# Kernel optimization log

Measured on AMD Instinct MI355X. Metric: run time of the kernel, lower is better.

The kernel has to match this reference:

```python
import jax, jax.numpy as jnp
from jax import lax

D_MODEL = 2048
BATCH = 1
SEQ = 8192
DEPTH = 2

GRID_W = 64
CTX_LEN = 256
HEAD_DIM = 128
N_BRANCH = 4
BRANCH_W = D_MODEL // N_BRANCH
A_HEADS = BRANCH_W // HEAD_DIM
A_KV_HEADS = A_HEADS // 2
KV_W = A_KV_HEADS * HEAD_DIM
ROPE_THETA = 10000.0
ROPE_HALF = HEAD_DIM // 4
Q_BLOCK = 128
B_GROUPS = 4
B_GROUP_W = BRANCH_W // B_GROUPS
POOL_WINDOWS = (2, 4, 8, 16)
C_GROUPS = 4
C_GROUP_W = BRANCH_W // C_GROUPS
C_CHUNK = 128
D_HEADS = BRANCH_W // HEAD_DIM
NA_WIN_H = 8
NA_WIN_W = 16
FFN_HIDDEN = -(-(8 * D_MODEL) // (3 * 256)) * 256
EPS = 1e-6

A_Q0 = 0
A_K0 = A_Q0 + A_HEADS * HEAD_DIM
A_V0 = A_K0 + KV_W
A_END = A_V0 + KV_W
B0 = A_END
B_END = B0 + BRANCH_W
C_U0 = B_END
C_V0 = C_U0 + BRANCH_W
C_END = C_V0 + BRANCH_W
D_Q0 = C_END
D_K0 = D_Q0 + D_HEADS * HEAD_DIM
D_V0 = D_K0 + D_HEADS * HEAD_DIM
D_END = D_V0 + D_HEADS * HEAD_DIM
G0 = D_END
IN_COLS = G0 + N_BRANCH * D_MODEL


def _rms(x, g):
    xf = x.astype(jnp.float32)
    y = xf * lax.rsqrt(jnp.mean(xf * xf, axis=-1, keepdims=True) + EPS)
    return (y * g.astype(jnp.float32)).astype(x.dtype)


def _layernorm(x, g, b):
    xf = x.astype(jnp.float32)
    mu = jnp.mean(xf, axis=-1, keepdims=True)
    var = jnp.mean(jnp.square(xf - mu), axis=-1, keepdims=True)
    y = (xf - mu) * lax.rsqrt(var + EPS) * g.astype(jnp.float32) + b.astype(jnp.float32)
    return y.astype(x.dtype)


def _modulate(h, shift, scale):
    return h * (1.0 + scale) + shift


def _heads(a):
    return a.reshape(a.shape[:-1] + (-1, HEAD_DIM))


def _rope_tables(n):
    t = jnp.arange(n)
    row = (t // GRID_W).astype(jnp.float32)
    col = (t % GRID_W).astype(jnp.float32)
    inv = ROPE_THETA ** (-jnp.arange(ROPE_HALF, dtype=jnp.float32) / ROPE_HALF)
    ang = jnp.concatenate([row[:, None] * inv, col[:, None] * inv], axis=-1)
    return jnp.cos(ang), jnp.sin(ang)


def _apply_rope(x, cos, sin):
    b, n, h, d = x.shape
    xr = x.reshape(b, n, h, 2, 2, ROPE_HALF)
    x1, x2 = xr[..., 0, :], xr[..., 1, :]
    cs = cos.reshape(n, 2, ROPE_HALF)[None, :, None].astype(x.dtype)
    sn = sin.reshape(n, 2, ROPE_HALF)[None, :, None].astype(x.dtype)
    return jnp.stack([x1 * cs - x2 * sn, x2 * cs + x1 * sn], axis=-2).reshape(b, n, h, d)


def _block_attention(q, k, v):
    b, n, h, d = q.shape
    hkv = k.shape[2]
    g = h // hkv
    qb = q.reshape(b, n // Q_BLOCK, Q_BLOCK, hkv, g, d).transpose(1, 0, 2, 3, 4, 5)
    scale = d ** -0.5

    def one(qblk):
        s = jnp.einsum('bqkgd,bskd->bkgqs', qblk, k).astype(jnp.float32) * scale
        p = jax.nn.softmax(s, axis=-1).astype(v.dtype)
        return jnp.einsum('bkgqs,bskd->bqkgd', p, v)

    o = lax.map(one, qb)
    return o.transpose(1, 0, 2, 3, 4, 5).reshape(b, n, h * d)


def _pool_mix(p, w, scale):
    b, n, _ = p.shape
    pg = p.reshape(b, n, B_GROUPS, B_GROUP_W).astype(jnp.float32)
    cs = jnp.concatenate([jnp.zeros_like(pg[:, :1]), jnp.cumsum(pg, axis=1)], axis=1)
    t = jnp.arange(n)[:, None]
    half = jnp.array(POOL_WINDOWS, jnp.int32)[None, :] // 2
    lo = jnp.clip(t - half, 0, n)
    hi = jnp.clip(t + half, 0, n)
    gidx = jnp.arange(B_GROUPS)[None, :]
    win = cs[:, hi, gidx] - cs[:, lo, gidx]
    mean = win / (hi - lo).astype(jnp.float32)[None, :, :, None]
    dlt = (mean - pg).astype(p.dtype)
    y = jnp.einsum('bngc,gce->bnge', dlt, w).reshape(b, n, BRANCH_W)
    return y * scale


def _chunk_mlp(u, v, g, bn, ws, bs):
    b, n, _ = v.shape
    vn = _layernorm(v, g, bn).reshape(b, n // C_CHUNK, C_CHUNK, C_GROUPS, C_GROUP_W)
    mixed = jnp.einsum('gpq,bkqgc->bkpgc', ws, vn) + bs.T[None, None, :, :, None]
    return u * mixed.reshape(b, n, BRANCH_W)


def _neighbourhood_attention(q, k, v, k_ctx, v_ctx, rpb, rows):
    b, n, h, d = q.shape
    wh = min(NA_WIN_H, rows)
    qg = q.reshape(b, rows, GRID_W, h, d)
    kg = k.reshape(b, rows, GRID_W, h, d)
    vg = v.reshape(b, rows, GRID_W, h, d)
    r = jnp.arange(rows)
    r0 = jnp.clip(r - wh // 2, 0, rows - wh)
    dr_idx = r0[:, None] + jnp.arange(wh)[None, :] - r[:, None] + (NA_WIN_H - 1)
    cc = jnp.arange(GRID_W)
    c0 = jnp.clip(cc - NA_WIN_W // 2, 0, GRID_W - NA_WIN_W)
    col_idx = c0[:, None] + jnp.arange(NA_WIN_W)[None, :]
    dc_idx = col_idx - cc[:, None] + (NA_WIN_W - 1)
    rpb_cols = rpb[:, :, dc_idx]
    scale = d ** -0.5
    n_loc = wh * NA_WIN_W

    def one_row(args):
        q_row, start, dr = args
        k_rows = lax.dynamic_slice_in_dim(kg, start, wh, axis=1)
        v_rows = lax.dynamic_slice_in_dim(vg, start, wh, axis=1)
        k_win = k_rows[:, :, col_idx]
        v_win = v_rows[:, :, col_idx]
        bias = rpb_cols[:, dr].transpose(0, 2, 1, 3).astype(jnp.float32)
        s_loc = jnp.einsum('bchd,bicjhd->bhcij', q_row, k_win).astype(jnp.float32) * scale + bias
        s_ctx = jnp.einsum('bchd,blhd->bhcl', q_row, k_ctx).astype(jnp.float32) * scale
        s = jnp.concatenate([s_loc.reshape(b, h, GRID_W, n_loc), s_ctx], axis=-1)
        p = jax.nn.softmax(s, axis=-1).astype(v.dtype)
        p_loc = p[..., :n_loc].reshape(b, h, GRID_W, wh, NA_WIN_W)
        p_ctx = p[..., n_loc:]
        return (jnp.einsum('bhcij,bicjhd->bchd', p_loc, v_win)
                + jnp.einsum('bhcl,blhd->bchd', p_ctx, v_ctx))

    o = lax.map(one_row, (qg.transpose(1, 0, 2, 3, 4), r0, dr_idx))
    return o.transpose(1, 0, 2, 3, 4).reshape(b, n, h * d)


def _merge(outs, gate_logits, w_br, w_o):
    y = jnp.einsum('bnik,ikd->bnid', outs, w_br)
    gates = jax.nn.sigmoid(gate_logits.reshape(y.shape))
    return jnp.sum(gates * y, axis=2) @ w_o


def _swiglu(h, wg, wu, wd):
    return (jax.nn.silu(h @ wg) * (h @ wu)) @ wd


def setup_inputs(seed: int = 0) -> dict:
    key = jax.random.key(seed)
    ks = jax.random.split(key, 25)
    L, D = DEPTH, D_MODEL

    def nrm(k, shape, s):
        return jax.random.normal(k, shape, jnp.float32) * s

    def gain(k, shape):
        return 1.0 + 0.02 * jax.random.normal(k, shape, jnp.float32)

    return {
        'x': nrm(ks[0], (BATCH, SEQ, D), 1.0),
        'c': nrm(ks[1], (BATCH, D), 1.0),
        'ctx': nrm(ks[2], (BATCH, CTX_LEN, D), 1.0),
        'c_ctx': nrm(ks[3], (D,), 1.0),
        'ada_w': nrm(ks[4], (L, D, 6 * D), 0.5 * D ** -0.5),
        'ada_b': nrm(ks[5], (L, 6 * D), 0.01),
        'norm_pre_mix': gain(ks[6], (L, D)),
        'norm_post_mix': gain(ks[7], (L, D)),
        'norm_pre_ffn': gain(ks[8], (L, D)),
        'norm_post_ffn': gain(ks[9], (L, D)),
        'w_in': nrm(ks[10], (L, D, IN_COLS), D ** -0.5),
        'a_q_norm': gain(ks[11], (L, HEAD_DIM)),
        'a_k_norm': gain(ks[12], (L, HEAD_DIM)),
        'b_w': nrm(ks[13], (L, B_GROUPS, B_GROUP_W, B_GROUP_W), B_GROUP_W ** -0.5),
        'b_scale': gain(ks[14], (L, BRANCH_W)),
        'c_norm_g': gain(ks[15], (L, BRANCH_W)),
        'c_norm_b': nrm(ks[16], (L, BRANCH_W), 0.02),
        'c_ws': nrm(ks[17], (L, C_GROUPS, C_CHUNK, C_CHUNK), C_CHUNK ** -0.5),
        'c_bs': gain(ks[18], (L, C_GROUPS, C_CHUNK)),
        'd_rpb': nrm(ks[19], (L, D_HEADS, 2 * NA_WIN_H - 1, 2 * NA_WIN_W - 1), 0.1),
        'w_br': nrm(ks[20], (L, N_BRANCH, BRANCH_W, D), BRANCH_W ** -0.5),
        'w_o': nrm(ks[21], (L, D, D), D ** -0.5),
        'w_gate': nrm(ks[22], (L, D, FFN_HIDDEN), D ** -0.5),
        'w_up': nrm(ks[23], (L, D, FFN_HIDDEN), D ** -0.5),
        'w_down': nrm(ks[24], (L, FFN_HIDDEN, D), FFN_HIDDEN ** -0.5),
    }


def reference(x, c, ctx, c_ctx, ada_w, ada_b, norm_pre_mix, norm_post_mix, norm_pre_ffn,
              norm_post_ffn, w_in, a_q_norm, a_k_norm, b_w, b_scale, c_norm_g, c_norm_b,
              c_ws, c_bs, d_rpb, w_br, w_o, w_gate, w_up, w_down):
    n = x.shape[1]
    rows = n // GRID_W
    cos, sin = _rope_tables(n)
    xl, xc = x, ctx
    for layer in range(DEPTH):
        last = layer == DEPTH - 1
        w = w_in[layer]
        mod_l = (jax.nn.silu(c) @ ada_w[layer] + ada_b[layer])[:, None, :]
        mod_c = (jax.nn.silu(c_ctx) @ ada_w[layer] + ada_b[layer])[None, None, :]
        sh_l, sc_l, g_l, shf_l, scf_l, gf_l = jnp.split(mod_l, 6, axis=-1)
        sh_c, sc_c, g_c, shf_c, scf_c, gf_c = jnp.split(mod_c, 6, axis=-1)

        hl = _modulate(_rms(xl, norm_pre_mix[layer]), sh_l, sc_l)
        hc = _modulate(_rms(xc, norm_pre_mix[layer]), sh_c, sc_c)

        if last:
            pc_a = hc @ w[:, A_K0:A_END]
            pc_d = hc @ w[:, D_K0:D_END]
        else:
            pc = hc @ w
            pc_a = pc[..., A_K0:A_END]
            pc_d = pc[..., D_K0:D_END]
        ka_c = _rms(_heads(pc_a[..., :KV_W]), a_k_norm[layer])
        va_c = _heads(pc_a[..., KV_W:])
        kd_c = _heads(pc_d[..., :BRANCH_W])
        vd_c = _heads(pc_d[..., BRANCH_W:])

        pl = hl @ w
        qa = _apply_rope(_rms(_heads(pl[..., A_Q0:A_K0]), a_q_norm[layer]), cos, sin)
        ka = _apply_rope(_rms(_heads(pl[..., A_K0:A_V0]), a_k_norm[layer]), cos, sin)
        va = _heads(pl[..., A_V0:A_END])
# ... rest of the reference not shown
```

## Files before the change

kernel.hip:

```cpp
#include <hip/hip_runtime.h>
#include <hip/hip_cooperative_groups.h>
#include <cstdio>
#include <cstdint>
namespace cg = cooperative_groups;

#ifndef MK_COOP
#define MK_COOP 1
#endif

typedef unsigned short bf16_t;
typedef short bf16x8 __attribute__((ext_vector_type(8)));
typedef float f32x4 __attribute__((ext_vector_type(4)));
typedef unsigned u32x4 __attribute__((ext_vector_type(4)));
typedef unsigned u32x2 __attribute__((ext_vector_type(2)));

constexpr int DM = 2048, SEQ = 8192, CTXL = 256, MR = SEQ + CTXL, NIN = 12288, FF = 5632, HD = 128, GW = 64;
constexpr int A_Q0 = 0, A_K0 = 512, A_V0 = 768, B0 = 1024, C_U0 = 1536, C_V0 = 2048, D_Q0 = 2560, D_K0 = 3072, D_V0 = 3584, G0 = 4096;
constexpr float EPS = 1e-6f;
constexpr int NTHR = 512, NWAVE = 8;
constexpr int LDS_BYTES = 147456;

enum { I_X = 0, I_C, I_CTX, I_CCTX, I_ADAW, I_ADAB, I_NPRE_MIX, I_NPOST_MIX, I_NPRE_FFN, I_NPOST_FFN, I_WIN, I_AQN, I_AKN, I_BW, I_BSCALE,
       I_CNG, I_CNB, I_CWS, I_CBS, I_RPB, I_WBR, I_WO, I_WG, I_WU, I_WD, N_IN };

// ... 39 lines not shown
        int wgid = (int)L; { const int q = nwg / NXCD, r = nwg % NXCD, xcd = wgid % NXCD, off = wgid / NXCD; wgid = (xcd < r ? xcd * (q + 1) : r * (q + 1) + (xcd - r) * q) + off; }
        const int nig = WGM * nN, gid = wgid / nig, fm = gid * WGM, gsz = (nM - fm) < WGM ? (nM - fm) : WGM;
        u.pm = fm + ((wgid % nig) % gsz); u.pn = (wgid % nig) / gsz; return true;
    }
    __device__ __forceinline__ void a_ready(const Unit&) const {}
    __device__ __forceinline__ void done(const Unit&) const {}
};
struct MergeOrder {
    StaticOrder base;
    __device__ bool next(int i, Unit& u) const { Unit t; if (!base.next(i >> 2, t)) return false; const int pass = i & 3; u.pm = pass * 33 + t.pm; u.pn = pass * 8 + t.pn; return true; }
    __device__ __forceinline__ void a_ready(const Unit&) const {}
    __device__ __forceinline__ void done(const Unit&) const {}
};

struct EpiIn {
    static constexpr bool PERM = true, AFTER_DRAIN = false;
    bf16_t* PL;
    __device__ __forceinline__ void operator()(const f32x4 (&acc)[2][2][4][2], const Unit& u, int wr, int wc, int fr, int fq) const {
        const bool gate = u.pn >= (G0 / 256);
#pragma unroll
        for (int ai = 0; ai < 2; ++ai)
#pragma unroll
            for (int m = 0; m < 4; ++m) {
                const int row = u.pm * 256 + ai * 128 + wr * 64 + m * 16 + fr;
#pragma unroll
                for (int bj = 0; bj < 2; ++bj) {
                    const int col = u.pn * 256 + bj * 128 + wc * 32 + 8 * fq;
                    f32x4 v0 = acc[ai][bj][m][0], v1 = acc[ai][bj][m][1];
                    if (gate) {
#pragma unroll
                        for (int e = 0; e < 4; ++e) { v0[e] = sigmoidf_(v0[e]); v1[e] = sigmoidf_(v1[e]); }
                    }
                    u32x4 w; w.x = pk2(v0[0], v0[1]); w.y = pk2(v0[2], v0[3]); w.z = pk2(v1[0], v1[1]); w.w = pk2(v1[2], v1[3]);
                    *(u32x4*)(PL + (size_t)row * NIN + col) = w;
                }
            }
    }
};
struct EpiScale {
    static constexpr bool PERM = true, AFTER_DRAIN = false;
    bf16_t* O; int ldc; const float* scale;
    __device__ __forceinline__ void operator()(const f32x4 (&acc)[2][2][4][2], const Unit& u, int wr, int wc, int fr, int fq) const {
#pragma unroll
        for (int bj = 0; bj < 2; ++bj) {
            const int col = u.pn * 256 + bj * 128 + wc * 32 + 8 * fq;
            const f32x4 s0 = *(const f32x4*)(scale + col), s1 = *(const f32x4*)(scale + col + 4);
#pragma unroll
            for (int ai = 0; ai < 2; ++ai)
#pragma unroll
                for (int m = 0; m < 4; ++m) {
                    const int row = u.pm * 256 + ai * 128 + wr * 64 + m * 16 + fr;
                    const f32x4 v0 = acc[ai][bj][m][0] * s0, v1 = acc[ai][bj][m][1] * s1;
                    u32x4 w; w.x = pk2(v0[0], v0[1]); w.y = pk2(v0[2], v0[3]); w.z = pk2(v1[0], v1[1]); w.w = pk2(v1[2], v1[3]);
                    *(u32x4*)(O + (size_t)row * ldc + col) = w;
                }
        }
    }
};
struct EpiMerge {
    static constexpr bool PERM = true, AFTER_DRAIN = false;
    const bf16_t* PL; float* MRG; bf16_t* MRGB;
    __device__ __forceinline__ void operator()(const f32x4 (&acc)[2][2][4][2], const Unit& u, int wr, int wc, int fr, int fq) const {
        const int pass = u.pm / 33, pm = u.pm - pass * 33, pn = u.pn & 7;
#pragma unroll
        for (int ai = 0; ai < 2; ++ai)
#pragma unroll
            for (int m = 0; m < 4; ++m) {
                const int row = pm * 256 + ai * 128 + wr * 64 + m * 16 + fr;
#pragma unroll
                for (int bj = 0; bj < 2; ++bj) {
                    const int col = pn * 256 + bj * 128 + wc * 32 + 8 * fq;
                    const u32x4 gw = *(const u32x4*)(PL + (size_t)row * NIN + G0 + pass * DM + col);
                    f32x4 v0 = acc[ai][bj][m][0], v1 = acc[ai][bj][m][1];
                    v0[0] *= bflo(gw.x); v0[1] *= bfhi(gw.x); v0[2] *= bflo(gw.y); v0[3] *= bfhi(gw.y);
                    v1[0] *= bflo(gw.z); v1[1] *= bfhi(gw.z); v1[2] *= bflo(gw.w); v1[3] *= bfhi(gw.w);
                    float* mp = MRG + (size_t)row * DM + col;
                    if (pass > 0) { v0 += *(const f32x4*)mp; v1 += *(const f32x4*)(mp + 4); }
                    if (pass < 3) { *(f32x4*)mp = v0; *(f32x4*)(mp + 4) = v1; }
                    else { u32x4 w; w.x = pk2(v0[0], v0[1]); w.y = pk2(v0[2], v0[3]); w.z = pk2(v1[0], v1[1]); w.w = pk2(v1[2], v1[3]);
                           *(u32x4*)(MRGB + (size_t)row * DM + col) = w; }
                }
            }
    }
};
struct EpiF32 {
    static constexpr bool PERM = true, AFTER_DRAIN = false;
    float* Y; int ldc;
    __device__ __forceinline__ void operator()(const f32x4 (&acc)[2][2][4][2], const Unit& u, int wr, int wc, int fr, int fq) const {
#pragma unroll
        for (int ai = 0; ai < 2; ++ai)
#pragma unroll
            for (int m = 0; m < 4; ++m) {
                const int row = u.pm * 256 + ai * 128 + wr * 64 + m * 16 + fr;
#pragma unroll
                for (int bj = 0; bj < 2; ++bj) {
                    const int col = u.pn * 256 + bj * 128 + wc * 32 + 8 * fq;
                    float* yp = Y + (size_t)row * ldc + col;
                    *(f32x4*)yp = acc[ai][bj][m][0]; *(f32x4*)(yp + 4) = acc[ai][bj][m][1];
                }
            }
    }
};
struct EpiSwiglu {
    static constexpr bool PERM = true, AFTER_DRAIN = false;
    bf16_t* H;
    __device__ __forceinline__ void operator()(const f32x4 (&acc)[2][2][4][2], const Unit& u, int wr, int wc, int fr, int fq) const {
#pragma unroll
        for (int ai = 0; ai < 2; ++ai)
#pragma unroll
            for (int m = 0; m < 4; ++m) {
                const int row = u.pm * 256 + ai * 128 + wr * 64 + m * 16 + fr;
                const int col = u.pn * 128 + wc * 32 + 8 * fq;
                f32x4 h0, h1;
#pragma unroll
                for (int e = 0; e < 4; ++e) { h0[e] = siluf_(acc[ai][0][m][0][e]) * acc[ai][1][m][0][e]; h1[e] = siluf_(acc[ai][0][m][1][e]) * acc[ai][1][m][1][e]; }
                u32x4 w; w.x = pk2(h0[0], h0[1]); w.y = pk2(h0[2], h0[3]); w.z = pk2(h1[0], h1[1]); w.w = pk2(h1[2], h1[3]);
                *(u32x4*)(H + (size_t)row * FF + col) = w;
            }
    }
// ... 48 lines not shown
        if (wr == 1) PG8_BAR;
        PG8_WAIT_V(2); PG8_BAR;
        PG8_STAGE(PG8_SB(1, 0), cB + kstep, voffB); PG8_STAGE(PG8_SA(1, 0), cA + kstep, voffA); PG8_STAGE(PG8_SB(1, 1), cB + hstepB + kstep, voffB);
        PG8_WAIT_V(6); PG8_BAR;
    } else {
        PG8_STAGE(PG8_SB(0, 0), cB, voffB); PG8_STAGE(PG8_SA(0, 0), cA, voffA); PG8_STAGE(PG8_SB(0, 1), cB + hstepB, voffB); PG8_STAGE(PG8_SA(0, 1), cA + hstepA, voffA);
        if (wr == 1) PG8_BAR;
        PG8_WAIT_V(4); PG8_BAR;
        PG8_STAGE(PG8_SB(1, 0), cB + kstep, voffB); PG8_STAGE(PG8_SA(1, 0), cA + kstep, voffA); PG8_STAGE(PG8_SB(1, 1), cB + hstepB + kstep, voffB);
        PG8_WAIT_V(6); PG8_BAR;
    }
    for (;;) {
        const bool has_next = S.next(ui + 1, nxt);
        const char* nA = has_next ? (const char*)g.A + (size_t)nxt.pm * tstepA : cA; const char* nB = has_next ? (const char*)g.Bt + (size_t)nxt.pn * tstepB : cB;
        for (int t = 0; t < nt; t += 2) {
            const bool last = (t == nt - 2);
            const char* a1 = cA + (size_t)(t + 1) * kstep;
            const char* a2 = last ? nA : cA + (size_t)(t + 2) * kstep; const char* b2 = last ? nB : cB + (size_t)(t + 2) * kstep;
            const char* a3 = a2 + kstep; const char* b3 = b2 + kstep;
            if (last && has_next) S.a_ready(nxt);
            if constexpr (SP2) {
            PG8_LDB(B0, 0, 0); PG8_LDB(B1, 0, 1); PG8_SCHED; PG8_LDA(At, 0, 0); PG8_STAGE(PG8_SA(1, 1), a1 + hstepA, voffA);
            PG8_WAIT_V(8); PG8_WAIT_L(0); PG8_BAR; PG8_MMA(0, 0, At, B0); PG8_MMA(0, 1, At, B1); PG8_BAR; PG8_SCHED;
            PG8_LDA(At, 0, 1); PG8_STAGE(PG8_SB(0, 0), b2, voffB); PG8_STAGE(PG8_SB(0, 1), b2 + hstepB, voffB); PG8_STAGE(PG8_SA(0, 0), a2, voffA);
            PG8_WAIT_V(8); PG8_WAIT_L(0); PG8_BAR; PG8_MMA(1, 0, At, B0); PG8_MMA(1, 1, At, B1); PG8_BAR; PG8_SCHED;
            PG8_LDB(B0, 1, 0); PG8_LDB(B1, 1, 1); PG8_SCHED; PG8_LDA(At, 1, 0); PG8_STAGE(PG8_SA(0, 1), a2 + hstepA, voffA);
            PG8_WAIT_V(8); PG8_WAIT_L(0); PG8_BAR; PG8_MMA(0, 0, At, B0); PG8_MMA(0, 1, At, B1); PG8_BAR; PG8_SCHED;
            PG8_LDA(At, 1, 1); PG8_STAGE(PG8_SB(1, 0), b3, voffB); PG8_STAGE(PG8_SB(1, 1), b3 + hstepB, voffB); PG8_STAGE(PG8_SA(1, 0), a3, voffA);
            PG8_WAIT_V(8); PG8_WAIT_L(0); PG8_BAR; PG8_MMA(1, 0, At, B0); PG8_MMA(1, 1, At, B1); PG8_BAR; PG8_SCHED;
            } else {
// ... 61 lines not shown
        *(u32x4*)(dst + (size_t)(drow0 + n) * dld + dk0 + 8 * c) = o;
    }
    __builtin_amdgcn_s_waitcnt(0); asm volatile("" ::: "memory");
}

__device__ __forceinline__ void convert_layer(const Args& a, unsigned char* lds, int l, int widx, int nw) {
    const int tid = otid(), wave = tid >> 6, lane = tid & 63;
    float* scr = (float*)(lds + wave * 16640);
    constexpr int I_IN = 32 * 192, I_BR = 4 * 8 * 32, I_O = 32 * 32, I_G = 32 * 88, I_D = 88 * 32, I_B = 16;
    constexpr int PLI = I_IN + I_BR + I_O + 2 * I_G + I_D + I_B;
    unsigned char* wb = a.ws + WS_W + (size_t)l * WPL;
    for (int it = widx; it < PLI; it += nw) {
        int r = it;
        if (r < I_IN) { const int kb = r / 192, nb = r % 192; tr_item(a.in[I_WIN] + (size_t)l * DM * NIN, NIN, kb * 64, nb * 64, (bf16_t*)(wb + W_IN), DM, nb * 64, kb * 64, scr, lane); continue; } r -= I_IN;
        if (r < I_BR) { const int i = r >> 8, rr = r & 255, kb = rr >> 5, nb = rr & 31;
            tr_item(a.in[I_WBR] + (size_t)(l * 4 + i) * 512 * DM, DM, kb * 64, nb * 64, (bf16_t*)(wb + W_BR) + (size_t)i * DM * 512, 512, nb * 64, kb * 64, scr, lane); continue; } r -= I_BR;
        if (r < I_O) { const int kb = r >> 5, nb = r & 31; tr_item(a.in[I_WO] + (size_t)l * DM * DM, DM, kb * 64, nb * 64, (bf16_t*)(wb + W_O), DM, nb * 64, kb * 64, scr, lane); continue; } r -= I_O;
        if (r < I_G) { const int kb = r / 88, nb = r % 88, n0 = nb * 64; tr_item(a.in[I_WG] + (size_t)l * DM * FF, FF, kb * 64, n0, (bf16_t*)(wb + W_GU), DM, (n0 >> 7) * 256 + (n0 & 127), kb * 64, scr, lane); continue; } r -= I_G;
        if (r < I_G) { const int kb = r / 88, nb = r % 88, n0 = nb * 64; tr_item(a.in[I_WU] + (size_t)l * DM * FF, FF, kb * 64, n0, (bf16_t*)(wb + W_GU), DM, (n0 >> 7) * 256 + 128 + (n0 & 127), kb * 64, scr, lane); continue; } r -= I_G;
        if (r < I_D) { const int kb = r >> 5, nb = r & 31; tr_item(a.in[I_WD] + (size_t)l * FF * DM, DM, kb * 64, nb * 64, (bf16_t*)(wb + W_D), FF, nb * 64, kb * 64, scr, lane); continue; } r -= I_D;
        { const int g = r >> 2, kb = (r >> 1) & 1, nb = r & 1;
          tr_item(a.in[I_BW] + (size_t)(l * 4 + g) * 128 * 128, 128, kb * 64, nb * 64, (bf16_t*)(wb + W_B), 512, g * 128 + nb * 64, g * 128 + kb * 64, scr, lane); }
    }
}
__device__ __forceinline__ void phase_prologue(const Args& a, unsigned char* lds, int vcu, int G) {
    const int tid = otid(), wave = tid >> 6;
    convert_layer(a, lds, 0, vcu * NWAVE + wave, G * NWAVE);
    for (int i = vcu * NTHR + tid; i < 2 * 32768; i += G * NTHR) {
        const int l = i >> 15, j = i & 32767, n = j >> 6, kc = j & 63;
        if ((n >> 7) != (kc >> 4)) *(u32x4*)((bf16_t*)(a.ws + WS_W + (size_t)l * WPL + W_B) + (size_t)n * 512 + kc * 8) = (u32x4){0u, 0u, 0u, 0u};
    }
// ... 79 lines not shown
    const int lo = max(t - half, 0), hi = min(t + half, n);
    float s[8];
#pragma unroll
    for (int e = 0; e < 8; ++e) s[e] = 0.f;
    for (int r = lo; r < hi; ++r) { const u32x4 w = *(const u32x4*)(PL + (size_t)(base + r) * NIN + B0 + lane * 8);
        s[0] += bflo(w.x); s[1] += bfhi(w.x); s[2] += bflo(w.y); s[3] += bfhi(w.y); s[4] += bflo(w.z); s[5] += bfhi(w.z); s[6] += bflo(w.w); s[7] += bfhi(w.w); }
    const float inv = 1.f / (float)(hi - lo);
    const u32x4 w = *(const u32x4*)(PL + (size_t)row * NIN + B0 + lane * 8);
    u32x4 o; o.x = pk2(s[0] * inv - bflo(w.x), s[1] * inv - bfhi(w.x)); o.y = pk2(s[2] * inv - bflo(w.y), s[3] * inv - bfhi(w.y));
    o.z = pk2(s[4] * inv - bflo(w.z), s[5] * inv - bfhi(w.z)); o.w = pk2(s[6] * inv - bflo(w.w), s[7] * inv - bfhi(w.w));
    *(u32x4*)(DLT + (size_t)row * 512 + lane * 8) = o;
}
constexpr int CP = 136;
__device__ __forceinline__ void cmix_unit(const Args& a, int layer, int unit, unsigned char* lds) {
    const int tid = otid(), wave = tid >> 6, lane = tid & 63, chunk = unit >> 2, g = unit & 3;
    const bf16_t* PL = (const bf16_t*)(a.ws + WS_PL); bf16_t* OUT = (bf16_t*)(a.ws + WS_OUTS) + (size_t)2 * MR * 512;
    bf16_t* vT = (bf16_t*)lds;
    bf16_t* wsL = (bf16_t*)(lds + 128 * CP * 2);
    float* st = (float*)(lds + 2 * 128 * CP * 2);
    const int t0 = chunk * 128;
    for (int i = 0; i < 16; ++i) {
        const int q = wave * 16 + i;
        const u32x4 w = *(const u32x4*)(PL + (size_t)(t0 + q) * NIN + C_V0 + lane * 8);
        float x[8] = {bflo(w.x), bfhi(w.x), bflo(w.y), bfhi(w.y), bflo(w.z), bfhi(w.z), bflo(w.w), bfhi(w.w)};
        float s = 0.f;
#pragma unroll
        for (int e = 0; e < 8; ++e) s += x[e];
        const float mean = wave_sum(s) * (1.f / 512.f); float q2 = 0.f;
#pragma unroll
        for (int e = 0; e < 8; ++e) { const float d = x[e] - mean; q2 += d * d; }
        const float rstd = 1.0f / sqrtf(wave_sum(q2) * (1.f / 512.f) + EPS);
// ... 15 lines not shown
    }
    __syncthreads();
    {
        const int fr = lane & 15, fq = lane >> 4;
        f32x4 acc[8];
#pragma unroll
        for (int nb = 0; nb < 8; ++nb) acc[nb] = (f32x4){0.f, 0.f, 0.f, 0.f};
#pragma unroll
        for (int ks = 0; ks < 4; ++ks) {
            const bf16x8 wf = *(const bf16x8*)(wsL + (wave * 16 + fr) * CP + ks * 32 + fq * 8);
#pragma unroll
            for (int nb = 0; nb < 8; ++nb) { const bf16x8 vf = *(const bf16x8*)(vT + (nb * 16 + fr) * CP + ks * 32 + fq * 8);
                acc[nb] = __builtin_amdgcn_mfma_f32_16x16x32_bf16(vf, wf, acc[nb], 0, 0, 0); }
        }
        const int p = wave * 16 + fr; const float bs = a.in[I_CBS][(layer * 4 + g) * 128 + p];
        const bf16_t* up = PL + (size_t)(t0 + p) * NIN + C_U0 + g * 128; bf16_t* op = OUT + (size_t)(t0 + p) * 512 + g * 128;
#pragma unroll
        for (int nb = 0; nb < 8; ++nb) { const int c = nb * 16 + 4 * fq; const u32x2 uw = *(const u32x2*)(up + c);
            u32x2 o; o.x = pk2((acc[nb][0] + bs) * bflo(uw.x), (acc[nb][1] + bs) * bfhi(uw.x)); o.y = pk2((acc[nb][2] + bs) * bflo(uw.y), (acc[nb][3] + bs) * bfhi(uw.y));
            *(u32x2*)(op + c) = o; }
    }
    __syncthreads();
}

template <int MODE>
__device__ __forceinline__ void attn_simple_item(const bf16_t* PL, int qcol, int kcol, int vcol, bf16_t* O, int qrow, int h, int kvh, int kbeg, int kend, const float* rpb, int lane) {
    constexpr float C = 0.088388347648318440f * 1.4426950408889634f;
    const int part = lane & 3;
    float q[32], o[32];
    { const bf16_t* qp = PL + (size_t)qrow * NIN + qcol + h * HD + part * 32;
#pragma unroll
// ... 176 lines not shown
    pv_d0(o, vb0 + SHM_V, pa0, pa1, pa2, pa3); partialSM(pA0, pA1, m_reg, mnA, alA);
    __syncthreads(); SWAIT(); SWRITE(1, SO);
    RESC(alA); __syncthreads();
  }
  SBAR(); qkt(pB0, pB1, K_lds + SHM_K, qr, r32, hi); HOOK(pB0, pB1, NT - 1);
  finishSM(pA0, pA1, alA, l_reg, pa0, pa1, pa2, pa3); SBAR();
  pv_d0(o, vb0, pa0, pa1, pa2, pa3); partialSM(pB0, pB1, m_reg, mnB, alB);
  __syncthreads(); RESC(alB);
  finishSM(pB0, pB1, alB, l_reg, pa0, pa1, pa2, pa3); SBAR();
  pv_d0(o, vb0 + SHM_V, pa0, pa1, pa2, pa3);
  if (hi == 0) li_l[r32] = l_reg; asm volatile("s_waitcnt lgkmcnt(0)" ::: "memory");
  float rli[16];
#pragma unroll
  for (int r = 0; r < 16; ++r) rli[r] = __builtin_amdgcn_rcpf(li_l[crow(r, hi)]);
  if (DIRECT) {
    bf16_t* Ow = Obf + (size_t)(wid * 32) * 512;
#pragma unroll
    for (int r = 0; r < 16; ++r) { const int orow = crow(r, hi);
#pragma unroll
      for (int d0 = 0; d0 < 4; ++d0) Ow[(size_t)orow * 512 + d0 * 32 + r32] = (bf16_t)f2bf(o[d0][r] * rli[r]); }
  } else {
    float* Ow = Opart + (size_t)(wid * 32) * 512;
#pragma unroll
    for (int r = 0; r < 16; ++r) { const int orow = crow(r, hi);
#pragma unroll
      for (int d0 = 0; d0 < 4; ++d0) Ow[(size_t)orow * 512 + d0 * 32 + r32] = o[d0][r] * rli[r]; }
    if (hi == 0) LSE[(size_t)(wid * 32 + r32) * 4] = m_reg * (SCALE * 1.4426950408889634f) + log2f(l_reg);
  }
  __syncthreads();
#undef KROW
#undef SLOAD
#undef SWRITE
#undef SWAIT
#undef RESC
#undef HOOK
// ... 24 lines not shown
    if (j + 1 < NT) SLOAD(j + 1);
    f32x16 p0, p1; float mn, al; bf16x8 pa0, pa1, pa2, pa3;
    qkt(p0, p1, K_lds, qr, r32, hi);
    if (j >= n0) na_hook(p0, p1, R0 + j - n0, qgr, qgc, hi, rpbh);
    partialSM(p0, p1, m_reg, mn, al);
    if (__any(al < 1.f)) { if (hi == 0) al_l[r32] = al; asm volatile("s_waitcnt lgkmcnt(0)" ::: "memory");
#pragma unroll
      for (int d = 0; d < 4; ++d)
#pragma unroll
        for (int r = 0; r < 16; ++r) o[d][r] *= al_l[crow(r, hi)]; }
    finishSM(p0, p1, al, l_reg, pa0, pa1, pa2, pa3); SBAR();
    pv_d0(o, vb0, pa0, pa1, pa2, pa3);
    __syncthreads();
  }
  if (hi == 0) li_l[r32] = l_reg; asm volatile("s_waitcnt lgkmcnt(0)" ::: "memory");
  bf16_t* Ow = Obf + (size_t)(wid * 32) * 512;
#pragma unroll
  for (int r = 0; r < 16; ++r) { const int orow = crow(r, hi); const float rl = __builtin_amdgcn_rcpf(li_l[orow]);
#pragma unroll
    for (int d0 = 0; d0 < 4; ++d0) Ow[(size_t)orow * 512 + d0 * 32 + r32] = (bf16_t)f2bf(o[d0][r] * rl); }
  __syncthreads();
#undef KROW
#undef SLOAD
}
}

__device__ __forceinline__ void phase_small(const Args& a, unsigned char* lds, int vcu, int G, int layer, bool last) {
    const int tid = otid(), wave = tid >> 6, lane = tid & 63;
    const int gw = vcu * NWAVE + wave, NGW = G * NWAVE;
    const int nrows = last ? SEQ : MR;
    for (int row = gw; row < MR; row += NGW) qk_prep_row(a, layer, row, lane);
    for (int row = gw; row < nrows; row += NGW) dlt_row(a, row, lane);
    const int nunits = (nrows / 128) * 4;
    for (int u = G - 1 - vcu; u < nunits; u += G) cmix_unit(a, layer, u, lds);
    const bf16_t* PL = (const bf16_t*)(a.ws + WS_PL); bf16_t* OD = (bf16_t*)(a.ws + WS_OUTS) + (size_t)3 * MR * 512;
    const float* rpb = a.in[I_RPB] + layer * 4 * 15 * 31;
    const int nu = 128 + (last ? 0 : 4);
    for (int u = vcu; u < nu; u += G) {
        if (u < 128) { const int h = u & 3, i = u >> 2, R0 = min(max(4 * i - 4, 0), 120);
            att::attn_unit_na(PL, i * 256, D_Q0 + h * HD, D_K0 + h * HD, D_V0 + h * HD, R0, rpb + h * 465, OD + (size_t)(i * 256) * 512 + h * HD, (char*)lds); }
        else { const int h = u - 128;
            att::attn_unit<0, true>(PL, SEQ, D_Q0 + h * HD, D_K0 + h * HD, D_V0 + h * HD, 4, SEQ, 4, 0, nullptr, OD + (size_t)SEQ * 512 + h * HD, nullptr, nullptr, (char*)lds); }
    }
}
constexpr size_t OPART_LSE = (size_t)2 * SEQ * 512 * 4;
__device__ __forceinline__ void phase_attn_a(const Args& a, unsigned char* lds, int vcu, int G, bool last) {
    const bf16_t* PL = (const bf16_t*)(a.ws + WS_PL); bf16_t* OA = (bf16_t*)(a.ws + WS_OUTS);
    float* Opart = (float*)(a.ws + WS_MRG); float* LSE = (float*)(a.ws + WS_MRG + OPART_LSE);
    const int nu = 256 + (last ? 0 : 4);
    for (int u = vcu; u < nu; u += G) {
        if (u < 256) { const int half = u >> 7, h = (u >> 5) & 3, qb = u & 31, kvh = h >> 1;
            att::attn_unit<0, false>(PL, qb * 256, A_Q0 + h * HD, A_K0 + kvh * HD, A_V0 + kvh * HD, 66, half * 4224, 66, 0, nullptr, nullptr,
                                     Opart + ((size_t)half * SEQ + qb * 256) * 512 + h * HD, LSE + ((size_t)half * SEQ + qb * 256) * 4 + h, (char*)lds); }
        else { const int h = u - 256, kvh = h >> 1;
            att::attn_unit<0, true>(PL, SEQ, A_Q0 + h * HD, A_K0 + kvh * HD, A_V0 + kvh * HD, 4, SEQ, 4, 0, nullptr, OA + (size_t)SEQ * 512 + h * HD, nullptr, nullptr, (char*)lds); }
    }
}
__device__ __forceinline__ void phase_combine_a(const Args& a, int vcu, int G) {
    const int tid = otid(), wave = tid >> 6, lane = tid & 63;
    const int gw = vcu * NWAVE + wave, NGW = G * NWAVE;
    const float* Opart = (const float*)(a.ws + WS_MRG); const float* LSE = (const float*)(a.ws + WS_MRG + OPART_LSE); bf16_t* OA = (bf16_t*)(a.ws + WS_OUTS);
    for (int row = gw; row < SEQ; row += NGW) {
        const float l0 = LSE[(size_t)row * 4 + (lane >> 4)], l1 = LSE[((size_t)SEQ + row) * 4 + (lane >> 4)];
        const float mx = fmaxf(l0, l1), w0 = exp2f(l0 - mx), w1 = exp2f(l1 - mx), inv = 1.f / (w0 + w1), c0 = w0 * inv, c1 = w1 * inv;
        const float* p0 = Opart + (size_t)row * 512 + lane * 8; const float* p1 = p0 + (size_t)SEQ * 512;
        const f32x4 a0 = *(const f32x4*)p0, a1 = *(const f32x4*)(p0 + 4), b0 = *(const f32x4*)p1, b1 = *(const f32x4*)(p1 + 4);
        const f32x4 r0 = a0 * c0 + b0 * c1, r1 = a1 * c0 + b1 * c1;
        u32x4 w; w.x = pk2(r0[0], r0[1]); w.y = pk2(r0[2], r0[3]); w.z = pk2(r1[0], r1[1]); w.w = pk2(r1[2], r1[3]);
        *(u32x4*)(OA + (size_t)row * 512 + lane * 8) = w;
    }
}

constexpr int NPHASE = 22;
__global__ void __launch_bounds__(NTHR, 2) fwd(Args a) {
    extern __shared__ __attribute__((aligned(16))) unsigned char lds[];
    const int G = gridDim.x, bx = blockIdx.x;
    const int vcu = (G % 8 == 0) ? (bx % 8) * (G / 8) + bx / 8 : bx;
    unsigned char* ws = a.ws;
    const float* MOD = (const float*)(ws + WS_CTL + CTL_MOD);
#if MK_COOP
    cg::grid_group grid = cg::this_grid();
#define SEAM(p) do { if (lo <= (p) && (p) + 1 < hi) grid.sync(); } while (0)
#else
#define SEAM(p) do { } while (0)
// ... 7 lines not shown
    if (IN(1)) { phase_rows<0>(a, vcu, G, MR, nullptr, nullptr, 0, a.in[I_NPRE_MIX], MOD, 0); } SEAM(1);
    {
        constexpr int l = 0; constexpr bool last = (l == 1); const int pb = 2 + l * 10;
        unsigned char* wb = ws + WS_W + (size_t)l * WPL;
        const float* modl = MOD + (size_t)l * 2 * NIN;
        const int Mrows = last ? SEQ : MR;
        if (IN(pb + 0)) {
            Gemm g{(const bf16_t*)(ws + WS_XN), (const bf16_t*)(wb + W_IN), DM, DM, DM}; StaticOrder S; S.init(MR, NIN, G, bx);
            EpiIn E{(bf16_t*)(ws + WS_PL)}; gemm_phase((PG8_LAS unsigned char*)lds, g, S, E);
        } SEAM(pb + 0);
        if (IN(pb + 1)) { phase_small(a, lds, vcu, G, l, last); } SEAM(pb + 1);
        if (IN(pb + 2)) { phase_attn_a(a, lds, vcu, G, last); } SEAM(pb + 2);
        if (IN(pb + 3)) {
            phase_combine_a(a, vcu, G);
            Gemm g{(const bf16_t*)(ws + WS_DLT), (const bf16_t*)(wb + W_B), 512, 512, 512}; StaticOrder S; S.init(Mrows, 512, G, bx);
            EpiScale E{(bf16_t*)(ws + WS_OUTS) + (size_t)1 * MR * 512, 512, a.in[I_BSCALE] + l * 512}; gemm_phase((PG8_LAS unsigned char*)lds, g, S, E);
        } SEAM(pb + 3);
        if (IN(pb + 4)) {
            Gemm g{(const bf16_t*)(ws + WS_OUTS), (const bf16_t*)(wb + W_BR), 512, 512, 512}; MergeOrder S; S.base.init(Mrows, DM, G, bx);
            EpiMerge E{(const bf16_t*)(ws + WS_PL), (float*)(ws + WS_MRG), (bf16_t*)(ws + WS_MRGB)}; gemm_phase((PG8_LAS unsigned char*)lds, g, S, E);
        } SEAM(pb + 4);
        if (IN(pb + 5)) {
            Gemm g{(const bf16_t*)(ws + WS_MRGB), (const bf16_t*)(wb + W_O), DM, DM, DM}; StaticOrder S; S.init(Mrows, DM, G, bx);
            EpiF32 E{(float*)(ws + WS_MRG), DM}; gemm_phase((PG8_LAS unsigned char*)lds, g, S, E);
        } SEAM(pb + 5);
        if (IN(pb + 6)) { phase_rows<1>(a, vcu, G, Mrows, a.in[I_NPOST_MIX] + l * DM, modl, 2, a.in[I_NPRE_FFN] + l * DM, modl, 3); } SEAM(pb + 6);
        if (IN(pb + 7)) {
            Gemm g{(const bf16_t*)(ws + WS_XN), (const bf16_t*)(wb + W_GU), DM, DM, DM}; StaticOrder S; S.init(Mrows, 2 * FF, G, bx);
            EpiSwiglu E{(bf16_t*)(ws + WS_H)}; gemm_phase((PG8_LAS unsigned char*)lds, g, S, E);
        } SEAM(pb + 7);
        if (IN(pb + 8)) {
            Gemm g{(const bf16_t*)(ws + WS_H), (const bf16_t*)(wb + W_D), FF, FF, FF}; StaticOrder S; S.init(Mrows, DM, G, bx);
            EpiF32 E{(float*)(ws + WS_MRG), DM}; gemm_phase((PG8_LAS unsigned char*)lds, g, S, E);
            if (bx >= 8) convert_layer(a, lds, 1, (bx - 8) * NWAVE + (otid() >> 6), (G - 8) * NWAVE);
        } SEAM(pb + 8);
// ... 5 lines not shown
        }
    {
        constexpr int l = 1; constexpr bool last = (l == 1); const int pb = 2 + l * 10;
        unsigned char* wb = ws + WS_W + (size_t)l * WPL;
        const float* modl = MOD + (size_t)l * 2 * NIN;
        const int Mrows = last ? SEQ : MR;
        if (IN(pb + 0)) {
            Gemm g{(const bf16_t*)(ws + WS_XN), (const bf16_t*)(wb + W_IN), DM, DM, DM}; StaticOrder S; S.init(MR, NIN, G, bx);
            EpiIn E{(bf16_t*)(ws + WS_PL)}; gemm_phase((PG8_LAS unsigned char*)lds, g, S, E);
        } SEAM(pb + 0);
        if (IN(pb + 1)) { phase_small(a, lds, vcu, G, l, last); } SEAM(pb + 1);
        if (IN(pb + 2)) { phase_attn_a(a, lds, vcu, G, last); } SEAM(pb + 2);
        if (IN(pb + 3)) {
            phase_combine_a(a, vcu, G);
            Gemm g{(const bf16_t*)(ws + WS_DLT), (const bf16_t*)(wb + W_B), 512, 512, 512}; StaticOrder S; S.init(Mrows, 512, G, bx);
            EpiScale E{(bf16_t*)(ws + WS_OUTS) + (size_t)1 * MR * 512, 512, a.in[I_BSCALE] + l * 512}; gemm_phase((PG8_LAS unsigned char*)lds, g, S, E);
        } SEAM(pb + 3);
        if (IN(pb + 4)) {
            Gemm g{(const bf16_t*)(ws + WS_OUTS), (const bf16_t*)(wb + W_BR), 512, 512, 512}; MergeOrder S; S.base.init(Mrows, DM, G, bx);
            EpiMerge E{(const bf16_t*)(ws + WS_PL), (float*)(ws + WS_MRG), (bf16_t*)(ws + WS_MRGB)}; gemm_phase((PG8_LAS unsigned char*)lds, g, S, E);
        } SEAM(pb + 4);
        if (IN(pb + 5)) {
            Gemm g{(const bf16_t*)(ws + WS_MRGB), (const bf16_t*)(wb + W_O), DM, DM, DM}; StaticOrder S; S.init(Mrows, DM, G, bx);
            EpiF32 E{(float*)(ws + WS_MRG), DM}; gemm_phase((PG8_LAS unsigned char*)lds, g, S, E);
        } SEAM(pb + 5);
        if (IN(pb + 6)) { phase_rows<1>(a, vcu, G, Mrows, a.in[I_NPOST_MIX] + l * DM, modl, 2, a.in[I_NPRE_FFN] + l * DM, modl, 3); } SEAM(pb + 6);
        if (IN(pb + 7)) {
            Gemm g{(const bf16_t*)(ws + WS_XN), (const bf16_t*)(wb + W_GU), DM, DM, DM}; StaticOrder S; S.init(Mrows, 2 * FF, G, bx);
            EpiSwiglu E{(bf16_t*)(ws + WS_H)}; gemm_phase((PG8_LAS unsigned char*)lds, g, S, E);
        } SEAM(pb + 7);
        if (IN(pb + 8)) {
            Gemm g{(const bf16_t*)(ws + WS_H), (const bf16_t*)(wb + W_D), FF, FF, FF}; StaticOrder S; S.init(Mrows, DM, G, bx);
            EpiF32 E{(float*)(ws + WS_MRG), DM}; gemm_phase((PG8_LAS unsigned char*)lds, g, S, E);
        } SEAM(pb + 8);
        if (IN(pb + 9)) {
// ... 40 lines not shown
```

Before: 3.761 ms.

## Fuse four branch projections into one K=2048 GEMM with in-loop gate rescaling

The branch outputs are now laid out interleaved in one row-major buffer of width DM, and the four per-branch 512x2048 projection weights are concatenated along K. The merge runs as a single GEMM with K=2048 instead of four passes that read and write a float32 accumulator. Per-branch sigmoid gates are applied by rescaling the accumulator at each branch boundary: multiply by the previous gate, divide by the next one. This removes the fp32 read-modify-write traffic and the extra passes, but the divide-by-gate trick risks precision loss when gates are near zero, and the hook adds a vmcnt(0) wait mid-loop.

```diff
diff --git a/kernel.hip b/kernel.hip
--- a/kernel.hip
+++ b/kernel.hip
@@ -77,7 +77,7 @@
 };
 
 struct EpiIn {
-    static constexpr bool PERM = true, AFTER_DRAIN = false;
+    static constexpr bool PERM = true, AFTER_DRAIN = false, KHOOK = false;
     bf16_t* PL;
     __device__ __forceinline__ void operator()(const f32x4 (&acc)[2][2][4][2], const Unit& u, int wr, int wc, int fr, int fq) const {
         const bool gate = u.pn >= (G0 / 256);
@@ -101,7 +101,7 @@
     }
 };
 struct EpiScale {
-    static constexpr bool PERM = true, AFTER_DRAIN = false;
+    static constexpr bool PERM = true, AFTER_DRAIN = false, KHOOK = false;
     bf16_t* O; int ldc; const float* scale;
     __device__ __forceinline__ void operator()(const f32x4 (&acc)[2][2][4][2], const Unit& u, int wr, int wc, int fr, int fq) const {
 #pragma unroll
@@ -121,33 +121,49 @@
     }
 };
 struct EpiMerge {
-    static constexpr bool PERM = true, AFTER_DRAIN = false;
-    const bf16_t* PL; float* MRG; bf16_t* MRGB;
+    static constexpr bool PERM = true, AFTER_DRAIN = false, KHOOK = true;
+    const bf16_t* PL; bf16_t* MRGB;
+    __device__ __forceinline__ void khook(f32x4 (&acc)[2][2][4][2], const Unit& u, int s, int wr, int wc, int fr, int fq) const {
+#pragma unroll
+        for (int ai = 0; ai < 2; ++ai)
+#pragma unroll
+            for (int m = 0; m < 4; ++m) {
+                const int row = u.pm * 256 + ai * 128 + wr * 64 + m * 16 + fr;
+#pragma unroll
+                for (int bj = 0; bj < 2; ++bj) {
+                    const int col = u.pn * 256 + bj * 128 + wc * 32 + 8 * fq;
+                    const bf16_t* gp = PL + (size_t)row * NIN + G0 + (s - 1) * DM + col;
+                    const u32x4 ga = *(const u32x4*)gp, gb = *(const u32x4*)(gp + DM);
+                    f32x4& v0 = acc[ai][bj][m][0]; f32x4& v1 = acc[ai][bj][m][1];
+                    v0[0] *= bflo(ga.x) * __builtin_amdgcn_rcpf(fmaxf(bflo(gb.x), 1e-30f)); v0[1] *= bfhi(ga.x) * __builtin_amdgcn_rcpf(fmaxf(bfhi(gb.x), 1e-30f));
+                    v0[2] *= bflo(ga.y) * __builtin_amdgcn_rcpf(fmaxf(bflo(gb.y), 1e-30f)); v0[3] *= bfhi(ga.y) * __builtin_amdgcn_rcpf(fmaxf(bfhi(gb.y), 1e-30f));
+                    v1[0] *= bflo(ga.z) * __builtin_amdgcn_rcpf(fmaxf(bflo(gb.z), 1e-30f)); v1[1] *= bfhi(ga.z) * __builtin_amdgcn_rcpf(fmaxf(bfhi(gb.z), 1e-30f));
+                    v1[2] *= bflo(ga.w) * __builtin_amdgcn_rcpf(fmaxf(bflo(gb.w), 1e-30f)); v1[3] *= bfhi(ga.w) * __builtin_amdgcn_rcpf(fmaxf(bfhi(gb.w), 1e-30f));
+                }
+            }
+        asm volatile("s_waitcnt vmcnt(0)" ::: "memory");
+    }
     __device__ __forceinline__ void operator()(const f32x4 (&acc)[2][2][4][2], const Unit& u, int wr, int wc, int fr, int fq) const {
-        const int pass = u.pm / 33, pm = u.pm - pass * 33, pn = u.pn & 7;
 #pragma unroll
         for (int ai = 0; ai < 2; ++ai)
 #pragma unroll
             for (int m = 0; m < 4; ++m) {
-                const int row = pm * 256 + ai * 128 + wr * 64 + m * 16 + fr;
+                const int row = u.pm * 256 + ai * 128 + wr * 64 + m * 16 + fr;
 #pragma unroll
                 for (int bj = 0; bj < 2; ++bj) {
-                    const int col = pn * 256 + bj * 128 + wc * 32 + 8 * fq;
-                    const u32x4 gw = *(const u32x4*)(PL + (size_t)row * NIN + G0 + pass * DM + col);
+                    const int col = u.pn * 256 + bj * 128 + wc * 32 + 8 * fq;
+                    const u32x4 gw = *(const u32x4*)(PL + (size_t)row * NIN + G0 + 3 * DM + col);
                     f32x4 v0 = acc[ai][bj][m][0], v1 = acc[ai][bj][m][1];
                     v0[0] *= bflo(gw.x); v0[1] *= bfhi(gw.x); v0[2] *= bflo(gw.y); v0[3] *= bfhi(gw.y);
                     v1[0] *= bflo(gw.z); v1[1] *= bfhi(gw.z); v1[2] *= bflo(gw.w); v1[3] *= bfhi(gw.w);
-                    float* mp = MRG + (size_t)row * DM + col;
-                    if (pass > 0) { v0 += *(const f32x4*)mp; v1 += *(const f32x4*)(mp + 4); }
-                    if (pass < 3) { *(f32x4*)mp = v0; *(f32x4*)(mp + 4) = v1; }
-                    else { u32x4 w; w.x = pk2(v0[0], v0[1]); w.y = pk2(v0[2], v0[3]); w.z = pk2(v1[0], v1[1]); w.w = pk2(v1[2], v1[3]);
-                           *(u32x4*)(MRGB + (size_t)row * DM + col) = w; }
+                    u32x4 w; w.x = pk2(v0[0], v0[1]); w.y = pk2(v0[2], v0[3]); w.z = pk2(v1[0], v1[1]); w.w = pk2(v1[2], v1[3]);
+                    *(u32x4*)(MRGB + (size_t)row * DM + col) = w;
                 }
             }
     }
 };
 struct EpiF32 {
-    static constexpr bool PERM = true, AFTER_DRAIN = false;
+    static constexpr bool PERM = true, AFTER_DRAIN = false, KHOOK = false;
     float* Y; int ldc;
     __device__ __forceinline__ void operator()(const f32x4 (&acc)[2][2][4][2], const Unit& u, int wr, int wc, int fr, int fq) const {
 #pragma unroll
@@ -165,7 +181,7 @@
     }
 };
 struct EpiSwiglu {
-    static constexpr bool PERM = true, AFTER_DRAIN = false;
+    static constexpr bool PERM = true, AFTER_DRAIN = false, KHOOK = false;
     bf16_t* H;
     __device__ __forceinline__ void operator()(const f32x4 (&acc)[2][2][4][2], const Unit& u, int wr, int wc, int fr, int fq) const {
 #pragma unroll
@@ -244,6 +260,7 @@
         const bool has_next = S.next(ui + 1, nxt);
         const char* nA = has_next ? (const char*)g.A + (size_t)nxt.pm * tstepA : cA; const char* nB = has_next ? (const char*)g.Bt + (size_t)nxt.pn * tstepB : cB;
         for (int t = 0; t < nt; t += 2) {
+            if constexpr (Epi::KHOOK) { if (t > 0 && (t & 7) == 0) E.khook(acc, cur, t >> 3, wr, wc, fr, fq); }
             const bool last = (t == nt - 2);
             const char* a1 = cA + (size_t)(t + 1) * kstep;
             const char* a2 = last ? nA : cA + (size_t)(t + 2) * kstep; const char* b2 = last ? nB : cB + (size_t)(t + 2) * kstep;
@@ -335,7 +352,7 @@
         int r = it;
         if (r < I_IN) { const int kb = r / 192, nb = r % 192; tr_item(a.in[I_WIN] + (size_t)l * DM * NIN, NIN, kb * 64, nb * 64, (bf16_t*)(wb + W_IN), DM, nb * 64, kb * 64, scr, lane); continue; } r -= I_IN;
         if (r < I_BR) { const int i = r >> 8, rr = r & 255, kb = rr >> 5, nb = rr & 31;
-            tr_item(a.in[I_WBR] + (size_t)(l * 4 + i) * 512 * DM, DM, kb * 64, nb * 64, (bf16_t*)(wb + W_BR) + (size_t)i * DM * 512, 512, nb * 64, kb * 64, scr, lane); continue; } r -= I_BR;
+            tr_item(a.in[I_WBR] + (size_t)(l * 4 + i) * 512 * DM, DM, kb * 64, nb * 64, (bf16_t*)(wb + W_BR), DM, nb * 64, i * 512 + kb * 64, scr, lane); continue; } r -= I_BR;
         if (r < I_O) { const int kb = r >> 5, nb = r & 31; tr_item(a.in[I_WO] + (size_t)l * DM * DM, DM, kb * 64, nb * 64, (bf16_t*)(wb + W_O), DM, nb * 64, kb * 64, scr, lane); continue; } r -= I_O;
         if (r < I_G) { const int kb = r / 88, nb = r % 88, n0 = nb * 64; tr_item(a.in[I_WG] + (size_t)l * DM * FF, FF, kb * 64, n0, (bf16_t*)(wb + W_GU), DM, (n0 >> 7) * 256 + (n0 & 127), kb * 64, scr, lane); continue; } r -= I_G;
         if (r < I_G) { const int kb = r / 88, nb = r % 88, n0 = nb * 64; tr_item(a.in[I_WU] + (size_t)l * DM * FF, FF, kb * 64, n0, (bf16_t*)(wb + W_GU), DM, (n0 >> 7) * 256 + 128 + (n0 & 127), kb * 64, scr, lane); continue; } r -= I_G;
@@ -445,7 +462,7 @@
 constexpr int CP = 136;
 __device__ __forceinline__ void cmix_unit(const Args& a, int layer, int unit, unsigned char* lds) {
     const int tid = otid(), wave = tid >> 6, lane = tid & 63, chunk = unit >> 2, g = unit & 3;
-    const bf16_t* PL = (const bf16_t*)(a.ws + WS_PL); bf16_t* OUT = (bf16_t*)(a.ws + WS_OUTS) + (size_t)2 * MR * 512;
+    const bf16_t* PL = (const bf16_t*)(a.ws + WS_PL); bf16_t* OUT = (bf16_t*)(a.ws + WS_OUTS) + 2 * 512;
     bf16_t* vT = (bf16_t*)lds;
     bf16_t* wsL = (bf16_t*)(lds + 128 * CP * 2);
     float* st = (float*)(lds + 2 * 128 * CP * 2);
@@ -491,7 +508,7 @@
                 acc[nb] = __builtin_amdgcn_mfma_f32_16x16x32_bf16(vf, wf, acc[nb], 0, 0, 0); }
         }
         const int p = wave * 16 + fr; const float bs = a.in[I_CBS][(layer * 4 + g) * 128 + p];
-        const bf16_t* up = PL + (size_t)(t0 + p) * NIN + C_U0 + g * 128; bf16_t* op = OUT + (size_t)(t0 + p) * 512 + g * 128;
+        const bf16_t* up = PL + (size_t)(t0 + p) * NIN + C_U0 + g * 128; bf16_t* op = OUT + (size_t)(t0 + p) * DM + g * 128;
 #pragma unroll
         for (int nb = 0; nb < 8; ++nb) { const int c = nb * 16 + 4 * fq; const u32x2 uw = *(const u32x2*)(up + c);
             u32x2 o; o.x = pk2((acc[nb][0] + bs) * bflo(uw.x), (acc[nb][1] + bs) * bfhi(uw.x)); o.y = pk2((acc[nb][2] + bs) * bflo(uw.y), (acc[nb][3] + bs) * bfhi(uw.y));
@@ -698,11 +715,11 @@
 #pragma unroll
   for (int r = 0; r < 16; ++r) rli[r] = __builtin_amdgcn_rcpf(li_l[crow(r, hi)]);
   if (DIRECT) {
-    bf16_t* Ow = Obf + (size_t)(wid * 32) * 512;
+    bf16_t* Ow = Obf + (size_t)(wid * 32) * DM;
 #pragma unroll
     for (int r = 0; r < 16; ++r) { const int orow = crow(r, hi);
 #pragma unroll
-      for (int d0 = 0; d0 < 4; ++d0) Ow[(size_t)orow * 512 + d0 * 32 + r32] = (bf16_t)f2bf(o[d0][r] * rli[r]); }
+      for (int d0 = 0; d0 < 4; ++d0) Ow[(size_t)orow * DM + d0 * 32 + r32] = (bf16_t)f2bf(o[d0][r] * rli[r]); }
   } else {
     float* Ow = Opart + (size_t)(wid * 32) * 512;
 #pragma unroll
@@ -757,11 +774,11 @@
     __syncthreads();
   }
   if (hi == 0) li_l[r32] = l_reg; asm volatile("s_waitcnt lgkmcnt(0)" ::: "memory");
-  bf16_t* Ow = Obf + (size_t)(wid * 32) * 512;
+  bf16_t* Ow = Obf + (size_t)(wid * 32) * DM;
 #pragma unroll
   for (int r = 0; r < 16; ++r) { const int orow = crow(r, hi); const float rl = __builtin_amdgcn_rcpf(li_l[orow]);
 #pragma unroll
-    for (int d0 = 0; d0 < 4; ++d0) Ow[(size_t)orow * 512 + d0 * 32 + r32] = (bf16_t)f2bf(o[d0][r] * rl); }
+    for (int d0 = 0; d0 < 4; ++d0) Ow[(size_t)orow * DM + d0 * 32 + r32] = (bf16_t)f2bf(o[d0][r] * rl); }
   __syncthreads();
 #undef KROW
 #undef SLOAD
@@ -776,14 +793,14 @@
     for (int row = gw; row < nrows; row += NGW) dlt_row(a, row, lane);
     const int nunits = (nrows / 128) * 4;
     for (int u = G - 1 - vcu; u < nunits; u += G) cmix_unit(a, layer, u, lds);
-    const bf16_t* PL = (const bf16_t*)(a.ws + WS_PL); bf16_t* OD = (bf16_t*)(a.ws + WS_OUTS) + (size_t)3 * MR * 512;
+    const bf16_t* PL = (const bf16_t*)(a.ws + WS_PL); bf16_t* OD = (bf16_t*)(a.ws + WS_OUTS) + 3 * 512;
     const float* rpb = a.in[I_RPB] + layer * 4 * 15 * 31;
     const int nu = 128 + (last ? 0 : 4);
     for (int u = vcu; u < nu; u += G) {
         if (u < 128) { const int h = u & 3, i = u >> 2, R0 = min(max(4 * i - 4, 0), 120);
-            att::attn_unit_na(PL, i * 256, D_Q0 + h * HD, D_K0 + h * HD, D_V0 + h * HD, R0, rpb + h * 465, OD + (size_t)(i * 256) * 512 + h * HD, (char*)lds); }
+            att::attn_unit_na(PL, i * 256, D_Q0 + h * HD, D_K0 + h * HD, D_V0 + h * HD, R0, rpb + h * 465, OD + (size_t)(i * 256) * DM + h * HD, (char*)lds); }
         else { const int h = u - 128;
-            att::attn_unit<0, true>(PL, SEQ, D_Q0 + h * HD, D_K0 + h * HD, D_V0 + h * HD, 4, SEQ, 4, 0, nullptr, OD + (size_t)SEQ * 512 + h * HD, nullptr, nullptr, (char*)lds); }
+            att::attn_unit<0, true>(PL, SEQ, D_Q0 + h * HD, D_K0 + h * HD, D_V0 + h * HD, 4, SEQ, 4, 0, nullptr, OD + (size_t)SEQ * DM + h * HD, nullptr, nullptr, (char*)lds); }
     }
 }
 constexpr size_t OPART_LSE = (size_t)2 * SEQ * 512 * 4;
@@ -796,7 +813,7 @@
             att::attn_unit<0, false>(PL, qb * 256, A_Q0 + h * HD, A_K0 + kvh * HD, A_V0 + kvh * HD, 66, half * 4224, 66, 0, nullptr, nullptr,
                                      Opart + ((size_t)half * SEQ + qb * 256) * 512 + h * HD, LSE + ((size_t)half * SEQ + qb * 256) * 4 + h, (char*)lds); }
         else { const int h = u - 256, kvh = h >> 1;
-            att::attn_unit<0, true>(PL, SEQ, A_Q0 + h * HD, A_K0 + kvh * HD, A_V0 + kvh * HD, 4, SEQ, 4, 0, nullptr, OA + (size_t)SEQ * 512 + h * HD, nullptr, nullptr, (char*)lds); }
+            att::attn_unit<0, true>(PL, SEQ, A_Q0 + h * HD, A_K0 + kvh * HD, A_V0 + kvh * HD, 4, SEQ, 4, 0, nullptr, OA + (size_t)SEQ * DM + h * HD, nullptr, nullptr, (char*)lds); }
     }
 }
 __device__ __forceinline__ void phase_combine_a(const Args& a, int vcu, int G) {
@@ -810,7 +827,7 @@
         const f32x4 a0 = *(const f32x4*)p0, a1 = *(const f32x4*)(p0 + 4), b0 = *(const f32x4*)p1, b1 = *(const f32x4*)(p1 + 4);
         const f32x4 r0 = a0 * c0 + b0 * c1, r1 = a1 * c0 + b1 * c1;
         u32x4 w; w.x = pk2(r0[0], r0[1]); w.y = pk2(r0[2], r0[3]); w.z = pk2(r1[0], r1[1]); w.w = pk2(r1[2], r1[3]);
-        *(u32x4*)(OA + (size_t)row * 512 + lane * 8) = w;
+        *(u32x4*)(OA + (size_t)row * DM + lane * 8) = w;
     }
 }
 
@@ -848,11 +865,11 @@
         if (IN(pb + 3)) {
             phase_combine_a(a, vcu, G);
             Gemm g{(const bf16_t*)(ws + WS_DLT), (const bf16_t*)(wb + W_B), 512, 512, 512}; StaticOrder S; S.init(Mrows, 512, G, bx);
-            EpiScale E{(bf16_t*)(ws + WS_OUTS) + (size_t)1 * MR * 512, 512, a.in[I_BSCALE] + l * 512}; gemm_phase((PG8_LAS unsigned char*)lds, g, S, E);
+            EpiScale E{(bf16_t*)(ws + WS_OUTS) + 512, DM, a.in[I_BSCALE] + l * 512}; gemm_phase((PG8_LAS unsigned char*)lds, g, S, E);
         } SEAM(pb + 3);
         if (IN(pb + 4)) {
-            Gemm g{(const bf16_t*)(ws + WS_OUTS), (const bf16_t*)(wb + W_BR), 512, 512, 512}; MergeOrder S; S.base.init(Mrows, DM, G, bx);
-            EpiMerge E{(const bf16_t*)(ws + WS_PL), (float*)(ws + WS_MRG), (bf16_t*)(ws + WS_MRGB)}; gemm_phase((PG8_LAS unsigned char*)lds, g, S, E);
+            Gemm g{(const bf16_t*)(ws + WS_OUTS), (const bf16_t*)(wb + W_BR), DM, DM, DM}; StaticOrder S; S.init(Mrows, DM, G, bx);
+            EpiMerge E{(const bf16_t*)(ws + WS_PL), (bf16_t*)(ws + WS_MRGB)}; gemm_phase((PG8_LAS unsigned char*)lds, g, S, E);
         } SEAM(pb + 4);
         if (IN(pb + 5)) {
             Gemm g{(const bf16_t*)(ws + WS_MRGB), (const bf16_t*)(wb + W_O), DM, DM, DM}; StaticOrder S; S.init(Mrows, DM, G, bx);
@@ -888,11 +905,11 @@
         if (IN(pb + 3)) {
             phase_combine_a(a, vcu, G);
             Gemm g{(const bf16_t*)(ws + WS_DLT), (const bf16_t*)(wb + W_B), 512, 512, 512}; StaticOrder S; S.init(Mrows, 512, G, bx);
-            EpiScale E{(bf16_t*)(ws + WS_OUTS) + (size_t)1 * MR * 512, 512, a.in[I_BSCALE] + l * 512}; gemm_phase((PG8_LAS unsigned char*)lds, g, S, E);
+            EpiScale E{(bf16_t*)(ws + WS_OUTS) + 512, DM, a.in[I_BSCALE] + l * 512}; gemm_phase((PG8_LAS unsigned char*)lds, g, S, E);
         } SEAM(pb + 3);
         if (IN(pb + 4)) {
-            Gemm g{(const bf16_t*)(ws + WS_OUTS), (const bf16_t*)(wb + W_BR), 512, 512, 512}; MergeOrder S; S.base.init(Mrows, DM, G, bx);
-            EpiMerge E{(const bf16_t*)(ws + WS_PL), (float*)(ws + WS_MRG), (bf16_t*)(ws + WS_MRGB)}; gemm_phase((PG8_LAS unsigned char*)lds, g, S, E);
+            Gemm g{(const bf16_t*)(ws + WS_OUTS), (const bf16_t*)(wb + W_BR), DM, DM, DM}; StaticOrder S; S.init(Mrows, DM, G, bx);
+            EpiMerge E{(const bf16_t*)(ws + WS_PL), (bf16_t*)(ws + WS_MRGB)}; gemm_phase((PG8_LAS unsigned char*)lds, g, S, E);
         } SEAM(pb + 4);
         if (IN(pb + 5)) {
             Gemm g{(const bf16_t*)(ws + WS_MRGB), (const bf16_t*)(wb + W_O), DM, DM, DM}; StaticOrder S; S.init(Mrows, DM, G, bx);
```

Result: faster. 3.668 ms (-2.5%).
